# Performance work log

Hardware: AMD Instinct MI355X
Metric: run time of the kernel (lower is better)

## Reference

```python
import jax, jax.numpy as jnp
from jax import lax
import numpy as np

D_MODEL = 1024
BATCH = 8
SEQ = 4096
DEPTH = 2

CHUNK = 64
NORM_EPS = 1e-5

RWKV_HEAD_DIM = 64
RWKV_WIDTH = D_MODEL
RWKV_HEADS = RWKV_WIDTH // RWKV_HEAD_DIM
RWKV_DECAY_RANK = 64
RWKV_ICL_RANK = 64
RWKV_GATE_RANK = 160
RWKV_GN_EPS = 64e-5

HGRN_HEAD_DIM = 128
HGRN_WIDTH = D_MODEL
HGRN_HEADS = HGRN_WIDTH // HGRN_HEAD_DIM

SSM_WIDTH = 2 * D_MODEL
SSM_HEAD_DIM = 64
SSM_HEADS = SSM_WIDTH // SSM_HEAD_DIM
SSM_GROUPS = 4
SSM_HEADS_PER_GROUP = SSM_HEADS // SSM_GROUPS
SSM_STATE = 128
SSM_CONV_WIDTH = 4
SSM_CONV_DIM = SSM_WIDTH + 2 * SSM_GROUPS * SSM_STATE

N_BRANCHES = 3
FFN_HIDDEN = ((8 * D_MODEL + 3 * 256 - 1) // (3 * 256)) * 256

RWKV_COLS = 3 * RWKV_WIDTH + RWKV_DECAY_RANK + RWKV_ICL_RANK + RWKV_GATE_RANK
HGRN_COLS = 4 * HGRN_WIDTH
SSM_COLS = SSM_WIDTH + SSM_CONV_DIM + SSM_HEADS
GATE_COLS = N_BRANCHES * D_MODEL
OFF_HGRN = RWKV_COLS
OFF_SSM = OFF_HGRN + HGRN_COLS
OFF_GATE = OFF_SSM + SSM_COLS
IN_COLS = OFF_GATE + GATE_COLS


def rmsnorm(x, gain):
    xf = x.astype(jnp.float32)
    y = xf * lax.rsqrt(jnp.mean(xf * xf, axis=-1, keepdims=True) + NORM_EPS)
    return (y * gain.astype(jnp.float32)).astype(x.dtype)


def to_chunks(t):
    b, s = t.shape[:2]
    return jnp.swapaxes(t.reshape(b, s // CHUNK, CHUNK, *t.shape[2:]), 0, 1)


def from_chunks(t):
    n, b = t.shape[:2]
    return jnp.swapaxes(t, 0, 1).reshape(b, n * CHUNK, *t.shape[3:])


def causal_mask():
    return jnp.tril(jnp.ones((CHUNK, CHUNK), dtype=bool))


def rwkv7_mixer(u, mu, w0, w_up, a0, a_up, g_up, k_k, k_a, r_k, gn_w, gn_b):
    b, s, _ = u.shape
    f32 = jnp.float32
    hd = (RWKV_HEADS, RWKV_HEAD_DIM)
    u_prev = jnp.pad(u, ((0, 0), (1, 0), (0, 0)))[:, :-1]
    u = u + (u_prev - u) * mu
    bounds = np.cumsum([RWKV_WIDTH, RWKV_WIDTH, RWKV_WIDTH, RWKV_DECAY_RANK, RWKV_ICL_RANK]).tolist()
    r, k, v, xw, xa, xg = jnp.split(u, bounds, axis=-1)
    log_w = -jnp.exp(-jax.nn.softplus(-(w0 + jnp.tanh(xw) @ w_up)) - 0.5)
    a = jax.nn.sigmoid(a0 + xa @ a_up)
    g = jax.nn.sigmoid(xg) @ g_up
    heads = lambda t: t.astype(f32).reshape(b, s, *hd)
    r, k, v, a, log_w = heads(r), heads(k), heads(v), heads(a), heads(log_w)
    kk = k * k_k.astype(f32).reshape(hd)
    kk = kk / jnp.maximum(jnp.sqrt(jnp.sum(kk * kk, axis=-1, keepdims=True)), 1e-12)
    k = k * (1.0 + (a - 1.0) * k_a.astype(f32).reshape(hd))

    def step(state, inp):
        r_t, w_t, k_t, v_t, ka_t, kb_t = inp
        sa = jnp.einsum('bhvk,bhk->bhv', state, ka_t)
        state = (state * w_t[:, :, None, :] + sa[..., None] * kb_t[:, :, None, :]
                 + v_t[..., None] * k_t[:, :, None, :])
        return state, jnp.einsum('bhvk,bhk->bhv', state, r_t)

    xs = tuple(jnp.moveaxis(t, 1, 0) for t in (r, jnp.exp(log_w), k, v, -kk, kk * a))
    state0 = jnp.zeros((b, RWKV_HEADS, RWKV_HEAD_DIM, RWKV_HEAD_DIM), f32)
    _, o = lax.scan(step, state0, xs)
    o = jnp.moveaxis(o, 0, 1)
    mean = jnp.mean(o, axis=-1, keepdims=True)
    var = jnp.mean(jnp.square(o - mean), axis=-1, keepdims=True)
    o = (o - mean) * lax.rsqrt(var + RWKV_GN_EPS) * gn_w.astype(f32).reshape(hd) + gn_b.astype(f32).reshape(hd)
    o = o + jnp.sum(r * k * r_k.astype(f32), axis=-1, keepdims=True) * v
    return o.reshape(b, s, RWKV_WIDTH).astype(u.dtype) * g


def hgrn2_mixer(u, lb, gn_w):
    b, s, _ = u.shape
    f32 = jnp.float32
    hd = (HGRN_HEADS, HGRN_HEAD_DIM)
    q, f_pre, i, g = jnp.split(u, 4, axis=-1)
    heads = lambda t: t.astype(f32).reshape(b, s, *hd)
    lb = lb.astype(f32).reshape(hd)
    log_f = jnp.logaddexp(jnp.log(lb), jnp.log1p(-lb) + jax.nn.log_sigmoid(heads(f_pre)))
    k = -jnp.expm1(log_f)
    q = jax.nn.silu(heads(q))
    v = heads(i)
    mask = causal_mask()[None, :, :, None, None]

    def step(state, inp):
        q_c, k_c, v_c, lf_c = inp
        cum = jnp.cumsum(lf_c, axis=1)
        decay = jnp.exp(jnp.where(mask, cum[:, :, None] - cum[:, None, :], -jnp.inf))
        scores = jnp.einsum('bthd,btshd,bshd->bths', q_c, decay, k_c)
        o = (jnp.einsum('bths,bshv->bthv', scores, v_c)
             + jnp.einsum('bthd,bhdv->bthv', q_c * jnp.exp(cum), state))
        last = cum[:, -1]
        state = (jnp.exp(last)[..., None] * state
                 + jnp.einsum('bshd,bshv->bhdv', k_c * jnp.exp(last[:, None] - cum), v_c))
        return state, o

    state0 = jnp.zeros((b, HGRN_HEADS, HGRN_HEAD_DIM, HGRN_HEAD_DIM), f32)
    _, o = lax.scan(step, state0, tuple(to_chunks(t) for t in (q, k, v, log_f)))
    o = from_chunks(o)
    o = o * lax.rsqrt(jnp.mean(o * o, axis=-1, keepdims=True) + NORM_EPS) * gn_w.astype(f32).reshape(hd)
    return o.reshape(b, s, HGRN_WIDTH).astype(u.dtype) * jax.nn.sigmoid(g)


def mamba2_mixer(u, conv_w, conv_b, dt_bias, a_log, d_skip, gn_w):
    b, s, _ = u.shape
    f32 = jnp.float32
    gh = (SSM_GROUPS, SSM_HEADS_PER_GROUP)
    z, xbc, dt = jnp.split(u, [SSM_WIDTH, SSM_WIDTH + SSM_CONV_DIM], axis=-1)
    xpad = jnp.pad(xbc, ((0, 0), (SSM_CONV_WIDTH - 1, 0), (0, 0)))
    conv = conv_b + sum(xpad[:, j:j + s] * conv_w[:, j] for j in range(SSM_CONV_WIDTH))
    xbc = jax.nn.silu(conv)
    x, bm, cm = jnp.split(xbc, [SSM_WIDTH, SSM_WIDTH + SSM_GROUPS * SSM_STATE], axis=-1)
    x = x.astype(f32).reshape(b, s, *gh, SSM_HEAD_DIM)
    bm = bm.astype(f32).reshape(b, s, SSM_GROUPS, SSM_STATE)
    cm = cm.astype(f32).reshape(b, s, SSM_GROUPS, SSM_STATE)
    dt = jax.nn.softplus(dt.astype(f32) + dt_bias.astype(f32)).reshape(b, s, *gh)
    log_a = dt * (-jnp.exp(a_log.astype(f32))).reshape(gh)
    mask = causal_mask()[None, :, :, None, None]

    def step(state, inp):
        x_c, b_c, c_c, dt_c, la_c = inp
        cum = jnp.cumsum(la_c, axis=1)
        decay = jnp.exp(jnp.where(mask, cum[:, :, None] - cum[:, None, :], -jnp.inf))
        cb = jnp.einsum('btgn,bsgn->btsg', c_c, b_c)
        y = jnp.einsum('btsg,btsgh,bsgh,bsghp->btghp', cb, decay, dt_c, x_c)
        y = y + jnp.einsum('btgn,bghpn->btghp', c_c, state) * jnp.exp(cum)[..., None]
        last = cum[:, -1]
        w_s = jnp.exp(last[:, None] - cum) * dt_c
        state = (jnp.exp(last)[..., None, None] * state
                 + jnp.einsum('bsgn,bsgh,bsghp->bghpn', b_c, w_s, x_c))
        return state, y

    state0 = jnp.zeros((b, *gh, SSM_HEAD_DIM, SSM_STATE), f32)
    _, y = lax.scan(step, state0, tuple(to_chunks(t) for t in (x, bm, cm, dt, log_a)))
    y = from_chunks(y) + d_skip.astype(f32).reshape(*gh, 1) * x
    y = y.reshape(b, s, SSM_WIDTH) * jax.nn.silu(z.astype(f32))
    y = y.reshape(b, s, SSM_GROUPS, SSM_WIDTH // SSM_GROUPS)
    y = y * lax.rsqrt(jnp.mean(y * y, axis=-1, keepdims=True) + NORM_EPS)
    return (y.reshape(b, s, SSM_WIDTH) * gn_w.astype(f32)).astype(u.dtype)


def setup_inputs(seed: int = 0) -> dict:
    key = jax.random.key(seed)
    ks = iter(jax.random.split(key, 40))
    L, D = DEPTH, D_MODEL
    nrm = lambda shape, scale: scale * jax.random.normal(next(ks), shape, jnp.float32)
    unif = lambda shape, lo, hi: jax.random.uniform(next(ks), shape, jnp.float32, lo, hi)
    x = nrm((BATCH, SEQ, D), 1.0)
    norm_mix = 1.0 + nrm((L, D), 0.02)
    w_in = nrm((L, D, IN_COLS), D ** -0.5)
    rwkv_mu = unif((L, RWKV_COLS), 0.0, 1.0)
    rwkv_w0 = unif((L, RWKV_WIDTH), -4.0, 0.0)
    rwkv_w_up = nrm((L, RWKV_DECAY_RANK, RWKV_WIDTH), 0.5 * RWKV_DECAY_RANK ** -0.5)
    rwkv_a0 = nrm((L, RWKV_WIDTH), 0.5)
    rwkv_a_up = nrm((L, RWKV_ICL_RANK, RWKV_WIDTH), 0.5 * RWKV_ICL_RANK ** -0.5)
    rwkv_g_up = nrm((L, RWKV_GATE_RANK, RWKV_WIDTH), RWKV_GATE_RANK ** -0.5)
    rwkv_k_k = 0.85 + nrm((L, RWKV_WIDTH), 0.02)
    rwkv_k_a = 1.0 + nrm((L, RWKV_WIDTH), 0.02)
    rwkv_r_k = nrm((L, RWKV_HEADS, RWKV_HEAD_DIM), 0.1)
    rwkv_gn_w = 1.0 + nrm((L, RWKV_WIDTH), 0.02)
    rwkv_gn_b = nrm((L, RWKV_WIDTH), 0.02)
    hgrn_lb_logits = nrm((L, HGRN_WIDTH), 0.5)
    hgrn_gn_w = 1.0 + nrm((L, HGRN_WIDTH), 0.02)
    ssm_conv_w = nrm((L, SSM_CONV_DIM, SSM_CONV_WIDTH), SSM_CONV_WIDTH ** -0.5)
    ssm_conv_b = nrm((L, SSM_CONV_DIM), 0.02)
    dt0 = jnp.exp(unif((L, SSM_HEADS), float(np.log(1e-3)), float(np.log(1e-1))))
    ssm_dt_bias = dt0 + jnp.log(-jnp.expm1(-dt0))
    ssm_a_log = jnp.log(unif((L, SSM_HEADS), 1.0, 16.0))
    ssm_d = 1.0 + nrm((L, SSM_HEADS), 0.1)
    ssm_gn_w = 1.0 + nrm((L, SSM_WIDTH), 0.02)
    w_branch = jnp.concatenate([nrm((L, RWKV_WIDTH, D), RWKV_WIDTH ** -0.5),
                                nrm((L, HGRN_WIDTH, D), HGRN_WIDTH ** -0.5),
                                nrm((L, SSM_WIDTH, D), SSM_WIDTH ** -0.5)], axis=1)
    w_out = nrm((L, D, D), D ** -0.5)
    norm_ffn = 1.0 + nrm((L, D), 0.02)
    w_ffn_in = nrm((L, D, 2 * FFN_HIDDEN), D ** -0.5)
    w_ffn_out = nrm((L, FFN_HIDDEN, D), FFN_HIDDEN ** -0.5)
    norm_final = 1.0 + nrm((D,), 0.02)
    return {'x': x, 'norm_mix': norm_mix, 'w_in': w_in,
            'rwkv_mu': rwkv_mu, 'rwkv_w0': rwkv_w0, 'rwkv_w_up': rwkv_w_up, 'rwkv_a0': rwkv_a0,
            'rwkv_a_up': rwkv_a_up, 'rwkv_g_up': rwkv_g_up, 'rwkv_k_k': rwkv_k_k, 'rwkv_k_a': rwkv_k_a,
            'rwkv_r_k': rwkv_r_k, 'rwkv_gn_w': rwkv_gn_w, 'rwkv_gn_b': rwkv_gn_b,
            'hgrn_lb_logits': hgrn_lb_logits, 'hgrn_gn_w': hgrn_gn_w,
            'ssm_conv_w': ssm_conv_w, 'ssm_conv_b': ssm_conv_b, 'ssm_dt_bias': ssm_dt_bias,
            'ssm_a_log': ssm_a_log, 'ssm_d': ssm_d, 'ssm_gn_w': ssm_gn_w,
            'w_branch': w_branch, 'w_out': w_out, 'norm_ffn': norm_ffn,
            'w_ffn_in': w_ffn_in, 'w_ffn_out': w_ffn_out, 'norm_final': norm_final}

# ... rest of the reference not shown
```

## Files before the change

### kernel.hip

```cpp
#include <hip/hip_runtime.h>
#include <hip/hip_cooperative_groups.h>
#include <stdint.h>
#include <stdio.h>
namespace cg = cooperative_groups;

typedef unsigned short u16;
using bf16x8 = __attribute__((ext_vector_type(8))) short;
using f32x4  = __attribute__((ext_vector_type(4))) float;
using u32x4 = __attribute__((ext_vector_type(4))) unsigned int;
using u32x2 = __attribute__((ext_vector_type(2))) unsigned int;

#define DM 1024
#define SEQ 4096
#define TTOK 32768
#define SL 512
#define NSEG 8
#define RS 4096
#define NTHR 256
#ifndef SCANPROBE
#define SCANPROBE 0
#endif

constexpr size_t al(size_t x) { return (x + 255) & ~(size_t)255; }
constexpr size_t WIN = 0;
constexpr size_t WWUP = WIN + (size_t)15872 * 1024;
constexpr size_t WAUP = WWUP + 65536;
constexpr size_t WGUP = WAUP + 65536;
constexpr size_t WBR = WGUP + 196608;
constexpr size_t WOUT = WBR + 4194304;
constexpr size_t WFFI = WOUT + 1048576;
constexpr size_t WFFO = WFFI + 5767168;
constexpr size_t W_LAYER = WFFO + 2883584;
constexpr size_t O_W = 0;
constexpr size_t O_H = al(O_W + 2 * W_LAYER * 2);
constexpr size_t O_URW = al(O_H + (size_t)RS * 1024 * 2);
constexpr size_t O_HQ = al(O_URW + (size_t)8 * 513 * 3456 * 2);
constexpr size_t O_HV = al(O_HQ + (size_t)RS * 1024 * 2);
constexpr size_t O_HG = al(O_HV + (size_t)RS * 1024 * 2);
constexpr size_t O_HW = al(O_HG + (size_t)RS * 1024 * 2);
constexpr size_t O_SZ = al(O_HW + (size_t)RS * 1024 * 4);
constexpr size_t O_SXBC = al(O_SZ + (size_t)RS * 2048 * 2);
constexpr size_t O_SDT = al(O_SXBC + (size_t)8 * 515 * 3072 * 2);
constexpr size_t O_SWD = al(O_SDT + (size_t)RS * 32 * 4);
constexpr size_t O_GATES = al(O_SWD + (size_t)RS * 32 * 4);
constexpr size_t O_LAW = al(O_GATES + (size_t)RS * 3072 * 2);
constexpr size_t O_LAA = al(O_LAW + (size_t)RS * 64 * 2);
constexpr size_t O_LAG = al(O_LAA + (size_t)RS * 64 * 2);
constexpr size_t O_SX2 = al(O_LAG + (size_t)RS * 192 * 2);
constexpr size_t O_RWW = al(O_SX2 + (size_t)RS * 3072 * 2);
constexpr size_t O_RWA = al(O_RWW + (size_t)RS * 1024 * 4);
constexpr size_t O_RWG = al(O_RWA + (size_t)RS * 1024 * 2);
constexpr size_t O_PR = al(O_RWG + (size_t)RS * 1024 * 2);
constexpr size_t O_PK = al(O_PR + (size_t)RS * 1024 * 2);
constexpr size_t O_PV = al(O_PK + (size_t)RS * 1024 * 2);
constexpr size_t O_PKA = al(O_PV + (size_t)RS * 1024 * 2);
constexpr size_t O_PKB = al(O_PKA + (size_t)RS * 1024 * 2);
constexpr size_t O_BONUS = al(O_PKB + (size_t)RS * 1024 * 2);
constexpr size_t O_SO = al(O_BONUS + (size_t)RS * 16 * 4);
constexpr size_t O_Y = al(O_SO + (size_t)RS * 4096 * 4);
constexpr size_t O_MERGED = al(O_Y + (size_t)RS * 4096 * 2);
constexpr size_t O_STRW = al(O_MERGED + (size_t)RS * 1024 * 2);
constexpr size_t O_STHG = al(O_STRW + (size_t)128 * 64 * 64 * 4);
constexpr size_t O_STSS = al(O_STHG + (size_t)64 * 128 * 128 * 4);
constexpr size_t O_END = al(O_STSS + (size_t)256 * 64 * 128 * 4);
constexpr size_t O_H2 = O_H;
constexpr size_t O_HID = al(O_H2 + (size_t)TTOK * 1024 * 2);
constexpr size_t O_END2 = al(O_HID + (size_t)TTOK * 2816 * 2);
constexpr size_t O_HK = O_END;
constexpr size_t O_GATES2 = al(O_HK + (size_t)RS * 1024 * 2);
constexpr size_t O_BAR = al(O_GATES2 + (size_t)RS * 3072 * 2);
static_assert(O_BAR + 16384 <= (size_t)536870912, "ws overflow");
static_assert(O_END2 <= (size_t)536870912, "ws overflow2");

#define LAS __attribute__((address_space(3)))
struct Params { const float* in[28]; float* out; char* ws; };
typedef const __attribute__((address_space(4))) Params* PP;

enum { PH_WCONV = 0, PH_NORM1, PH_INPROJ, PH_ELEM, PH_LORA, PH_RPREP, PH_SCAN, PH_POST, PH_MERGE, PH_OUT,
       PH_NORM2, PH_FFI, PH_FFO, PH_FINAL };

__device__ __forceinline__ float bf2f(u16 u) { return __uint_as_float(((unsigned)u) << 16); }
__device__ __forceinline__ u16 f2bf(float f) { unsigned u = __float_as_uint(f); u += 0x7fffu + ((u >> 16) & 1u); return (u16)(u >> 16); }
__device__ __forceinline__ float sigm(float x) { return 1.f / (1.f + __expf(-x)); }
__device__ __forceinline__ float wave_sum(float x) {
#pragma unroll
  for (int o = 32; o; o >>= 1) x += __shfl_xor(x, o);
  return x;
}
__device__ __forceinline__ f32x4 cvt4(u32x2 v) {
  f32x4 r; r.x = __uint_as_float(v.x << 16); r.y = __uint_as_float(v.x & 0xffff0000u);
  r.z = __uint_as_float(v.y << 16); r.w = __uint_as_float(v.y & 0xffff0000u); return r;
}
template <int CTRL> __device__ __forceinline__ float dppf(float x) {
// ... 29 lines not shown
__device__ __forceinline__ void tconv(const float* __restrict__ src, int K, int Nsrc, u16* __restrict__ dst, int Kpad, int Npad,
                      int kind, int bid, int nb, char* smem) {
  float(*tile)[65] = (float(*)[65])smem;
  const int tn = Npad >> 6, tk = Kpad >> 6, tid = tidx();
  for (int t = bid; t < tn * tk; t += nb) {
    const int n0 = (t % tn) << 6, k0 = (t / tn) << 6;
    const int nn4 = (tid & 15) * 4, c = remap_col(kind, n0 + nn4, Nsrc);
#pragma unroll
    for (int i = 0; i < 4; i++) {
      const int kk = (tid >> 4) + 16 * i, k = k0 + kk;
      f32x4 v = (f32x4){0.f, 0.f, 0.f, 0.f};
      if (k < K && c >= 0) v = *(const f32x4*)(src + (size_t)k * Nsrc + c);
      tile[kk][nn4] = v[0]; tile[kk][nn4 + 1] = v[1]; tile[kk][nn4 + 2] = v[2]; tile[kk][nn4 + 3] = v[3];
    }
    __syncthreads();
#pragma unroll
    for (int i = 0; i < 8; i++) {
      const int n2 = (tid >> 5) + 8 * i, kk = (tid & 31) * 2;
      *(unsigned*)(dst + (size_t)(n0 + n2) * Kpad + k0 + kk) = pk2(tile[kk][n2], tile[kk + 1][n2]);
    }
    __syncthreads();
  }
}
__device__ __forceinline__ void ph_wconv(PP p, int bid, int nb, char* smem) {
  for (int l = 0; l < 2; l++) {
    u16* W = (u16*)(p->ws + O_W) + (size_t)l * W_LAYER;
    tconv(p->in[2] + (size_t)l * 1024 * 15680, 1024, 15680, W + WIN, 1024, 15872, 1, bid, nb, smem);
    tconv(p->in[5] + (size_t)l * 64 * 1024, 64, 1024, W + WWUP, 64, 1024, 0, bid, nb, smem);
    tconv(p->in[7] + (size_t)l * 64 * 1024, 64, 1024, W + WAUP, 64, 1024, 0, bid, nb, smem);
    tconv(p->in[8] + (size_t)l * 160 * 1024, 160, 1024, W + WGUP, 192, 1024, 0, bid, nb, smem);
    tconv(p->in[22] + (size_t)l * 4096 * 1024, 4096, 1024, W + WBR, 4096, 1024, 0, bid, nb, smem);
    tconv(p->in[23] + (size_t)l * 1024 * 1024, 1024, 1024, W + WOUT, 1024, 1024, 0, bid, nb, smem);
    tconv(p->in[25] + (size_t)l * 1024 * 5632, 1024, 5632, W + WFFI, 1024, 5632, 2, bid, nb, smem);
    tconv(p->in[26] + (size_t)l * 2816 * 1024, 2816, 1024, W + WFFO, 2816, 1024, 0, bid, nb, smem);
  }
}

__device__ __forceinline__ void rmsnorm_rows(const float* __restrict__ xs, const float* __restrict__ gain, u16* dst, float* dstf,
                             int nrows, int mode, int seg, int bid, int nb) {
  const int lane = tidx() & 63, wv = tidx() >> 6;
  for (int r = bid * 4 + wv; r < nrows; r += nb * 4) {
    size_t srow = (mode == 0) ? ((size_t)(r >> 9) * SEQ + seg * SL + (r & 511)) : (size_t)r;
    const float4* xp = (const float4*)(xs + srow * DM);
    float4 v[4]; float ss = 0.f;
#pragma unroll
    for (int i = 0; i < 4; i++) { v[i] = xp[lane + 64 * i]; ss += v[i].x * v[i].x + v[i].y * v[i].y + v[i].z * v[i].z + v[i].w * v[i].w; }
    ss = wave_sum(ss);
    float rstd = rsqrtf(ss * (1.f / DM) + 1e-5f);
#pragma unroll
// ... 71 lines not shown
  RD_A(fa0, 0)
#pragma unroll 1
  for (int kt = 0; kt < nkt; kt += 2) {
    KSTEP(fa0, fa1, kt)
    KSTEP(fa1, fa0, kt + 1)
  }
  RAW_BARRIER();
}
#define ACC_ZERO(acc) { _Pragma("unroll") for (int i = 0; i < (int)(sizeof(acc) / sizeof(acc[0])); i++) _Pragma("unroll") for (int j = 0; j < 4; j++) acc[i][j] = (f32x4){0.f, 0.f, 0.f, 0.f}; }
#define EPI_LOOP(BODY) { constexpr int MI_ = (int)(sizeof(acc) / sizeof(acc[0])); const int lane_ = tidx() & 63, wave_ = tidx() >> 6, wm_ = wave_ >> 1, wn_ = wave_ & 1; \
  _Pragma("unroll") for (int i = 0; i < MI_; i++) { _Pragma("unroll") for (int j = 0; j < 4; j++) { \
    const int row = m0 + wm_ * (MI_ * 16) + i * 16 + (lane_ & 15); const int col = n0 + wn_ * 64 + j * 16 + (lane_ >> 4) * 4; const f32x4 v = acc[i][j]; BODY } \
    asm volatile("" ::: "memory"); } }
#define EPI_LOOP2(LOAD, STORE) { constexpr int MI_ = (int)(sizeof(acc) / sizeof(acc[0])); const int lane_ = tidx() & 63, wave_ = tidx() >> 6, wm_ = wave_ >> 1, wn_ = wave_ & 1; \
  _Pragma("unroll") for (int i = 0; i < MI_; i++) { f32x4 l0[4], l1[4]; \
    _Pragma("unroll") for (int j = 0; j < 4; j++) { \
      const int row = m0 + wm_ * (MI_ * 16) + i * 16 + (lane_ & 15); const int col = n0 + wn_ * 64 + j * 16 + (lane_ >> 4) * 4; LOAD } \
    asm volatile("" ::: "memory"); \
    _Pragma("unroll") for (int j = 0; j < 4; j++) { \
      const int row = m0 + wm_ * (MI_ * 16) + i * 16 + (lane_ & 15); const int col = n0 + wn_ * 64 + j * 16 + (lane_ >> 4) * 4; const f32x4 v = acc[i][j]; STORE } \
    asm volatile("" ::: "memory"); } }
#define COLJ(j) (n0 + ((tidx() >> 6) & 1) * 64 + (j) * 16 + ((tidx() & 63) >> 4) * 4)
__device__ __forceinline__ void ph_inproj(PP p, int layer, int seg, int bid, int nb, char* smem) {
  const u16* W = (const u16*)(p->ws + O_W) + (size_t)layer * W_LAYER + WIN;
  const u16* H = (const u16*)(p->ws + O_H);
  u16* urw = (u16*)(p->ws + O_URW); u16* hq = (u16*)(p->ws + O_HQ); u16* hv = (u16*)(p->ws + O_HV); u16* hg = (u16*)(p->ws + O_HG);
  float* hw = (float*)(p->ws + O_HW); u16* hk = (u16*)(p->ws + O_HK); u16* sz = (u16*)(p->ws + O_SZ); u16* sxbc = (u16*)(p->ws + O_SXBC);
  float* sdt = (float*)(p->ws + O_SDT); u16* gates = (u16*)(p->ws + ((seg & 1) ? O_GATES2 : O_GATES));
  const float* lbl = p->in[14];
  const float* dtb = p->in[18] + layer * 32;
  for (int t = bid; t < 16 * 124; t += nb) {
    const int m0 = (t & 15) * 256, n0 = (t >> 4) * 128;
    f32x4 acc[8][4]; ACC_ZERO(acc);
    gemm_kloop(H + (size_t)m0 * 1024, 1024, W + (size_t)n0 * 1024, 1024, 32, acc, smem);
    if (n0 < 3456) {
      EPI_LOOP({ if (col < 3360) *(u32x2*)(urw + ((size_t)((row >> 9) * 513 + 1 + (row & 511))) * 3456 + col) = pack4v(v); })
    } else if (n0 < 7552) {
      const int which = (n0 - 3456) >> 10;
      if (which == 0) { EPI_LOOP({ int cc = (col - 3456) & 1023; *(u32x2*)(hq + (size_t)row * 1024 + cc) = pack4v(v * sigm4(v)); }) }
      else if (which == 1) {
        f32x4 lbj[4];
#pragma unroll
        for (int j = 0; j < 4; j++) {
          int cc = (COLJ(j) - 3456) & 1023;
          f32x4 l0 = *(const f32x4*)(lbl + cc), l1 = *(const f32x4*)(lbl + 1024 + cc);
#pragma unroll
          for (int e = 0; e < 4; e++) lbj[j][e] = layer == 0 ? 0.f : 1.f / (1.f + __expf(l0[e] - l1[e]));
        }
        EPI_LOOP({ int cc = (col - 3456) & 1023; const f32x4 lb = lbj[j];
                   f32x4 sg = sigm4(v); f32x4 w = lb + (1.f - lb) * sg; f32x4 lf;
// ... 19 lines not shown
      EPI_LOOP({ int c = col - 12800; *(u32x2*)(gates + (size_t)row * 3072 + c) = pack4v(sigm4(v)); })
    }
  }
}

__device__ __forceinline__ void ph_elem(PP p, int layer, int seg, int bid, int nb) {
  const u16* urw = (const u16*)(p->ws + O_URW);
  const float* mu = p->in[3] + layer * 3360;
  u16* law = (u16*)(p->ws + O_LAW); u16* laa = (u16*)(p->ws + O_LAA); u16* lag = (u16*)(p->ws + O_LAG);
  const int gt = bid * NTHR + tidx(), gs = nb * NTHR;
#pragma unroll 1
  for (int idx = gt; idx < RS * 80; idx += gs) {
    const int r = idx / 80, gq = idx - r * 80;
    if (gq >= 72) { u32x2 z; z.x = 0; z.y = 0; *(u32x2*)(lag + (size_t)r * 192 + 160 + (gq - 72) * 4) = z; continue; }
    const int col = 3072 + gq * 4;
    const size_t ro = (size_t)((r >> 9) * 513 + 1 + (r & 511)) * 3456;
    f32x4 cur = cvt4(*(const u32x2*)(urw + ro + col)), prv = cvt4(*(const u32x2*)(urw + ro - 3456 + col));
    f32x4 m4 = *(const f32x4*)(mu + col);
    f32x4 val = cur + (prv - cur) * m4;
    if (gq < 16) *(u32x2*)(law + (size_t)r * 64 + gq * 4) = pack4(tanhf(val[0]), tanhf(val[1]), tanhf(val[2]), tanhf(val[3]));
    else if (gq < 32) *(u32x2*)(laa + (size_t)r * 64 + (gq - 16) * 4) = pack4(val[0], val[1], val[2], val[3]);
    else *(u32x2*)(lag + (size_t)r * 192 + (gq - 32) * 4) = pack4(sigm(val[0]), sigm(val[1]), sigm(val[2]), sigm(val[3]));
  }
  const u16* sxbc = (const u16*)(p->ws + O_SXBC); u16* sx2 = (u16*)(p->ws + O_SX2);
  const float* cw = p->in[16] + (size_t)layer * 3072 * 4; const float* cb = p->in[17] + layer * 3072;
#pragma unroll 1
  for (int idx = gt; idx < (RS / 4) * 384; idx += gs) {
    const int rb = idx / 384, cg = idx - rb * 384, r = rb * 4, ch = cg * 8;
    const size_t ro = (size_t)((r >> 9) * 515 + (r & 511)) * 3072 + ch;
    u32x4 xin[7];
#pragma unroll
    for (int j = 0; j < 7; j++) xin[j] = *(const u32x4*)(sxbc + ro + (size_t)j * 3072);
    f32x4 w4[8];
#pragma unroll
    for (int c = 0; c < 8; c++) w4[c] = *(const f32x4*)(cw + (size_t)(ch + c) * 4);
    f32x4 b0 = *(const f32x4*)(cb + ch), b1 = *(const f32x4*)(cb + ch + 4);
#pragma unroll
    for (int rr = 0; rr < 4; rr++) {
      float o[8];
#pragma unroll
      for (int c = 0; c < 8; c++) {
        float acc = c < 4 ? b0[c] : b1[c - 4];
#pragma unroll
        for (int j = 0; j < 4; j++) {
          const unsigned wd = xin[rr + j][c >> 1];
          const float xv = (c & 1) ? __uint_as_float(wd & 0xffff0000u) : __uint_as_float(wd << 16);
          acc = fmaf(xv, w4[c][j], acc);
        }
        o[c] = acc * sigm(acc);
      }
      u32x4 ov; ov.x = pk2(o[0], o[1]); ov.y = pk2(o[2], o[3]); ov.z = pk2(o[4], o[5]); ov.w = pk2(o[6], o[7]);
      *(u32x4*)(sx2 + (size_t)(r + rr) * 3072 + ch) = ov;
    }
  }
}

__device__ __forceinline__ void ph_lora(PP p, int layer, int bid, int nb, char* smem) {
  const u16* W = (const u16*)(p->ws + O_W) + (size_t)layer * W_LAYER;
  float* rww = (float*)(p->ws + O_RWW); u16* rwa = (u16*)(p->ws + O_RWA); u16* rwg = (u16*)(p->ws + O_RWG);
  const float* w0 = p->in[4] + layer * 1024; const float* a0 = p->in[6] + layer * 1024;
  for (int t = bid; t < 3 * 256; t += nb) {
    const int job = t >> 8, tt = t & 255, m0 = (tt & 31) * 128, n0 = (tt >> 5) * 128;
    f32x4 acc[4][4]; ACC_ZERO(acc);
    if (job == 0) {
      gemm_kloop((const u16*)(p->ws + O_LAW) + (size_t)m0 * 64, 64, W + WWUP + (size_t)n0 * 64, 64, 2, acc, smem);
      f32x4 pj[4];
#pragma unroll
      for (int j = 0; j < 4; j++) pj[j] = *(const f32x4*)(w0 + COLJ(j));
      EPI_LOOP({ f32x4 sg = sigm4(pj[j] + v); f32x4 o; o[0] = __expf(-0.60653066f * sg[0]); o[1] = __expf(-0.60653066f * sg[1]); o[2] = __expf(-0.60653066f * sg[2]); o[3] = __expf(-0.60653066f * sg[3]);
                 *(f32x4*)(rww + (size_t)row * 1024 + col) = o; })
    } else if (job == 1) {
      gemm_kloop((const u16*)(p->ws + O_LAA) + (size_t)m0 * 64, 64, W + WAUP + (size_t)n0 * 64, 64, 2, acc, smem);
      f32x4 pj[4];
#pragma unroll
      for (int j = 0; j < 4; j++) pj[j] = *(const f32x4*)(a0 + COLJ(j));
      EPI_LOOP({ *(u32x2*)(rwa + (size_t)row * 1024 + col) = pack4v(sigm4(pj[j] + v)); })
    } else {
      gemm_kloop((const u16*)(p->ws + O_LAG) + (size_t)m0 * 192, 192, W + WGUP + (size_t)n0 * 192, 192, 6, acc, smem);
      EPI_LOOP({ *(u32x2*)(rwg + (size_t)row * 1024 + col) = pack4v(v); })
    }
  }
// ... 340 lines not shown
        else gm = *(const f32x4*)(gam + d0 + 4 * g);
#pragma unroll
        for (int vt = 0; vt < 2; vt++) accS[dt2][vt] *= gm;
#pragma unroll
        for (int a2 = 0; a2 < 2; a2++) {
          bf16x8 ak = *(const bf16x8*)(KH + (d0 + c) * KHLD + 32 * a2 + 8 * g);
#pragma unroll
          for (int vt = 0; vt < 2; vt++) {
            bf16x8 bv = *(const bf16x8*)(VT + (16 * vt + c) * KHLD + 32 * a2 + 8 * g);
            accS[dt2][vt] = __builtin_amdgcn_mfma_f32_16x16x32_bf16(ak, bv, accS[dt2][vt], 0, 0, 0);
          }
        }
      }
    }
    __syncthreads();
  }
  if (save)
#pragma unroll
  for (int i = 0; i < 2; i++)
#pragma unroll
    for (int j = 0; j < 2; j++) *(f32x4*)(a.state + (size_t)((i * 2 + j) * 256 + tid) * 4) = accS[i][j];
}

__device__ __forceinline__ void chunk_dispatch(PP p, int layer, int ct, bool first, bool save, char* smem) {
  float* so = (float*)(p->ws + O_SO);
  ChunkArgs a;
  if (ct < 256) {
    const int vs = ct & 3, h = (ct >> 2) & 7, b = ct >> 5;
    const size_t ro = (size_t)b * SL * 1024 + h * 128;
    a.q = (const u16*)(p->ws + O_HQ) + ro; a.k = (const u16*)(p->ws + O_HK) + ro; a.v = (const u16*)(p->ws + O_HV) + ro + vs * 32;
    a.lf = (const float*)(p->ws + O_HW) + ro; a.o = so + (size_t)b * SL * 4096 + 1024 + h * 128 + vs * 32;
    a.state = (float*)(p->ws + O_STHG) + (size_t)ct * 4096; a.ld = 1024; a.ldlf = 1024; a.expA = 0.f;
    chunk_task<false>(a, first, save, smem);
  } else {
    const int t2 = ct - 256, vs = t2 & 1, hd = (t2 >> 1) & 31, b = t2 >> 6, g = hd >> 3;
    const u16* x2 = (const u16*)(p->ws + O_SX2) + (size_t)b * SL * 3072;
    a.q = x2 + 2560 + g * 128; a.k = x2 + 2048 + g * 128; a.v = x2 + hd * 64 + vs * 32;
    a.lf = (const float*)(p->ws + O_SDT) + (size_t)b * SL * 32 + hd; a.o = so + (size_t)b * SL * 4096 + 2048 + hd * 64 + vs * 32;
    a.state = (float*)(p->ws + O_STSS) + (size_t)t2 * 4096; a.ld = 3072; a.ldlf = 32; a.expA = __expf(p->in[19][layer * 32 + hd]);
    chunk_task<true>(a, first, save, smem);
  }
}
__device__ __forceinline__ void rwkv_dispatch(PP p, int task, bool first, bool save, char* smem) {
  float* so = (float*)(p->ws + O_SO);
  ScanArgs a;
  const int h = task & 15, b = task >> 4;
  const size_t ro = (size_t)b * SL * 1024 + h * 64;
  a.pr = (const u16*)(p->ws + O_PR) + ro; a.pk = (const u16*)(p->ws + O_PK) + ro; a.pka = (const u16*)(p->ws + O_PKA) + ro; a.pkb = (const u16*)(p->ws + O_PKB) + ro;
  a.pv = (const u16*)(p->ws + O_PV) + ro; a.pw = (const float*)(p->ws + O_RWW) + ro; a.pvs = nullptr;
  a.po = so + (size_t)b * SL * 4096 + h * 64; a.state = (float*)(p->ws + O_STRW) + (size_t)(b * 16 + h) * 4096;
  a.sr = a.sk = a.sab = a.sv = a.sw = 1024; a.svs = 0; a.so = 4096;
  __builtin_amdgcn_s_setprio(3);
  scan_task<64, true, false, false, 4>(a, first, save, smem);
  __builtin_amdgcn_s_setprio(0);
}
template <int BR> __device__ __forceinline__ void merge_tile(PP p, int layer, int seg, int t, char* smem);
__device__ __forceinline__ void merge_item(PP p, int layer, int seg, int t, char* smem);
__device__ __forceinline__ void ph_scan(PP p, int layer, int seg, int bid, int nb, char* smem, volatile LAS unsigned* bw) {
  const bool first = (seg == 0);
  unsigned* ctr = (unsigned*)(p->ws + O_BAR) + 3520;
  const unsigned base = (unsigned)(layer * NSEG + seg) * (unsigned)(1024 + nb);
  if (bid < 128) { rwkv_dispatch(p, bid, first, true, smem); __syncthreads(); }
#pragma unroll 1
  for (;;) {
    if (tidx() == 0) *bw = __hip_atomic_fetch_add(ctr, 1u, __ATOMIC_RELAXED, __HIP_MEMORY_SCOPE_AGENT);
    __syncthreads();
    const unsigned it = *bw - base;
    __syncthreads();
    if (it >= 1024u) break;
    if (it < 256u) { if (seg > 0) merge_item(p, layer, seg - 1, (int)it, smem); }
    else chunk_dispatch(p, layer, (int)it - 256, first, true, smem);
    __syncthreads();
  }
}

__device__ __forceinline__ void ph_post(PP p, int layer, int bid, int nb) {
  const float* so = (const float*)(p->ws + O_SO); u16* y = (u16*)(p->ws + O_Y);
  const int lane = tidx() & 63, wv = tidx() >> 6;
  {
    u16* urw = (u16*)(p->ws + O_URW);
    const int gt = bid * NTHR + tidx(), gs = nb * NTHR;
    for (int idx = gt; idx < 8 * 3456; idx += gs) { int b = idx / 3456, c = idx - b * 3456; urw[(size_t)(b * 513) * 3456 + c] = urw[(size_t)(b * 513 + 512) * 3456 + c]; }
  }
  const u16* pv = (const u16*)(p->ws + O_PV); const u16* rwg = (const u16*)(p->ws + O_RWG); const float* bonus = (const float*)(p->ws + O_BONUS);
  const float* gnw = p->in[12] + layer * 1024; const float* gnb = p->in[13] + layer * 1024;
  const u16* hg = (const u16*)(p->ws + O_HG); const float* hgn = p->in[15] + layer * 1024;
  const u16* sx2 = (const u16*)(p->ws + O_SX2); const u16* sz = (const u16*)(p->ws + O_SZ);
  const float* dsk = p->in[20] + layer * 32; const float* sgn = p->in[21] + layer * 2048;
#pragma unroll 1
  for (int task = bid * 4 + wv; task < RS * 12; task += nb * 4) {
    const int r = task / 12, s = task - r * 12;
    if (s < 4) {
      const int col = s * 256 + lane * 4;
      f32x4 o = *(const f32x4*)(so + (size_t)r * 4096 + col);
      const float mean = red16(o[0] + o[1] + o[2] + o[3]) * (1.f / 64.f);
      f32x4 d = o - mean;
      const float var = red16(d[0] * d[0] + d[1] * d[1] + d[2] * d[2] + d[3] * d[3]) * (1.f / 64.f);
      f32x4 on = d * rsqrtf(var + 64e-5f) * *(const f32x4*)(gnw + col) + *(const f32x4*)(gnb + col);
      on += bonus[r * 16 + (col >> 6)] * cvt4(*(const u32x2*)(pv + (size_t)r * 1024 + col));
      on *= cvt4(*(const u32x2*)(rwg + (size_t)r * 1024 + col));
      *(u32x2*)(y + (size_t)r * 4096 + col) = pack4(on[0], on[1], on[2], on[3]);
    } else if (s < 8) {
      const int c = (s - 4) * 256 + lane * 4;
      f32x4 o = *(const f32x4*)(so + (size_t)r * 4096 + 1024 + c);
      float ss = red16(o[0] * o[0] + o[1] * o[1] + o[2] * o[2] + o[3] * o[3]);
      ss += __shfl_xor(ss, 16);
      const float rstd = rsqrtf(ss * (1.f / 128.f) + 1e-5f);
      f32x4 on = o * rstd * *(const f32x4*)(hgn + c) * cvt4(*(const u32x2*)(hg + (size_t)r * 1024 + c));
      *(u32x2*)(y + (size_t)r * 4096 + 1024 + c) = pack4(on[0], on[1], on[2], on[3]);
    } else {
      const int g = s - 8, ch = g * 512 + lane * 8;
      f32x4 o0 = *(const f32x4*)(so + (size_t)r * 4096 + 2048 + ch), o1 = *(const f32x4*)(so + (size_t)r * 4096 + 2048 + ch + 4);
      u32x4 xr = *(const u32x4*)(sx2 + (size_t)r * 3072 + ch), zr = *(const u32x4*)(sz + (size_t)r * 2048 + ch);
      u32x2 t0; t0.x = xr.x; t0.y = xr.y; u32x2 t1; t1.x = xr.z; t1.y = xr.w;
      u32x2 z0; z0.x = zr.x; z0.y = zr.y; u32x2 z1; z1.x = zr.z; z1.y = zr.w;
      const float dk = dsk[ch >> 6];
      f32x4 y0 = (o0 + dk * cvt4(t0)) * cvt4(z0), y1 = (o1 + dk * cvt4(t1)) * cvt4(z1);
      float ss = y0[0] * y0[0] + y0[1] * y0[1] + y0[2] * y0[2] + y0[3] * y0[3] + y1[0] * y1[0] + y1[1] * y1[1] + y1[2] * y1[2] + y1[3] * y1[3];
      ss = red16(ss); ss += __shfl_xor(ss, 16); ss += __shfl_xor(ss, 32);
      const float rstd = rsqrtf(ss * (1.f / 512.f) + 1e-5f);
      y0 = y0 * rstd * *(const f32x4*)(sgn + ch); y1 = y1 * rstd * *(const f32x4*)(sgn + ch + 4);
      u32x4 ov; ov.x = pk2(y0[0], y0[1]); ov.y = pk2(y0[2], y0[3]); ov.z = pk2(y1[0], y1[1]); ov.w = pk2(y1[2], y1[3]);
      *(u32x4*)(y + (size_t)r * 4096 + 2048 + ch) = ov;
    }
  }
}

#define MT_ROW(row) ((size_t)(((row) >> 9) * 515 + 3 + ((row) & 511)) * 1536)
template <int BR>
__device__ __forceinline__ void merge_tile(PP p, int layer, int seg, int t, char* smem) {
  const u16* W = (const u16*)(p->ws + O_W) + (size_t)layer * W_LAYER + WBR;
  const u16* Y = (const u16*)(p->ws + O_Y); const u16* gp = (const u16*)(p->ws + ((seg & 1) ? O_GATES2 : O_GATES)) + BR * 1024; u16* mg = (u16*)(p->ws + O_MERGED);
  float* mt = (float*)(p->ws + O_SXBC);
  constexpr int k0 = BR * 1024, nkt = BR == 2 ? 64 : 32;
  const int m0 = (t & 31) * 128, n0 = (t >> 5) * 128;
  f32x4 acc[4][4]; ACC_ZERO(acc);
  gemm_kloop(Y + (size_t)m0 * 4096 + k0, 4096, W + (size_t)n0 * 4096 + k0, 4096, nkt, acc, smem);
  EPI_LOOP2({ l0[j] = cvt4(*(const u32x2*)(gp + (size_t)row * 3072 + col)); if (BR > 0) l1[j] = *(const f32x4*)(mt + MT_ROW(row) + col); else l1[j] = f4z(); },
            { const f32x4 gsum = l1[j] + l0[j] * v; if (BR < 2) *(f32x4*)(mt + MT_ROW(row) + col) = gsum; else *(u32x2*)(mg + (size_t)row * 1024 + col) = pack4v(gsum); })
}
__device__ __forceinline__ void merge_item(PP p, int layer, int seg, int t, char* smem) {
  merge_tile<0>(p, layer, seg, t, smem);
  merge_tile<1>(p, layer, seg, t, smem);
  merge_tile<2>(p, layer, seg, t, smem);
}
__device__ __forceinline__ void ph_merge(PP p, int layer, int seg, int bid, int nb, char* smem) {
#pragma unroll 1
  for (int t = bid; t < 256; t += nb) merge_item(p, layer, seg, t, smem);
}
__device__ __forceinline__ void ph_out(PP p, int layer, int seg, int bid, int nb, char* smem) {
  const u16* W = (const u16*)(p->ws + O_W) + (size_t)layer * W_LAYER + WOUT;
  const u16* mg = (const u16*)(p->ws + O_MERGED);
  const float* xs = layer == 0 ? p->in[0] : p->out;
  for (int t = bid; t < 256; t += nb) {
    const int m0 = (t & 31) * 128, n0 = (t >> 5) * 128;
    f32x4 acc[4][4]; ACC_ZERO(acc);
    gemm_kloop(mg + (size_t)m0 * 1024, 1024, W + (size_t)n0 * 1024, 1024, 32, acc, smem);
    EPI_LOOP2({ size_t gr = (size_t)(row >> 9) * SEQ + seg * SL + (row & 511); l0[j] = *(const f32x4*)(xs + gr * 1024 + col); },
              { size_t gr = (size_t)(row >> 9) * SEQ + seg * SL + (row & 511); *(f32x4*)(p->out + gr * 1024 + col) = l0[j] + v; })
  }
}
__device__ __forceinline__ void ph_ffi(PP p, int layer, int bid, int nb, char* smem) {
  const u16* W = (const u16*)(p->ws + O_W) + (size_t)layer * W_LAYER + WFFI;
  const u16* H2 = (const u16*)(p->ws + O_H2); u16* hid = (u16*)(p->ws + O_HID);
  for (int t = bid; t < 128 * 44; t += nb) {
    const int m0 = (t & 127) * 256, n0 = (t >> 7) * 128;
    f32x4 acc[8][4]; ACC_ZERO(acc);
    gemm_kloop(H2 + (size_t)m0 * 1024, 1024, W + (size_t)n0 * 1024, 1024, 32, acc, smem);
    const int lane = tidx() & 63, wave = tidx() >> 6, wm = wave >> 1, wn = wave & 1;
#pragma unroll
    for (int i = 0; i < 8; i++)
#pragma unroll
      for (int j = 0; j < 4; j += 2) {
        const int row = m0 + wm * 128 + i * 16 + (lane & 15);
        const int ng = n0 + wn * 64 + j * 16 + (lane >> 4) * 4;
        const int hc = (ng >> 5) * 16 + (ng & 15);
        const f32x4 g = acc[i][j], u = acc[i][j + 1];
        *(u32x2*)(hid + (size_t)row * 2816 + hc) = pack4v(g * sigm4(g) * u);
      }
  }
}
__device__ __forceinline__ void ph_ffo(PP p, int layer, int bid, int nb, char* smem) {
  const u16* W = (const u16*)(p->ws + O_W) + (size_t)layer * W_LAYER + WFFO;
  const u16* hid = (const u16*)(p->ws + O_HID);
  for (int t = bid; t < 128 * 8; t += nb) {
    const int m0 = (t & 127) * 256, n0 = (t >> 7) * 128;
    f32x4 acc[8][4]; ACC_ZERO(acc);
    gemm_kloop(hid + (size_t)m0 * 2816, 2816, W + (size_t)n0 * 2816, 2816, 88, acc, smem);
    float* outp = p->out;
    EPI_LOOP2({ l0[j] = *(const f32x4*)(outp + (size_t)row * 1024 + col); }, { *(f32x4*)(outp + (size_t)row * 1024 + col) = l0[j] + v; })
  }
}

__device__ __forceinline__ void ph_norm1(PP p, int layer, int seg, int bid, int nb) {
  if (seg == 0) {
    u16* urw = (u16*)(p->ws + O_URW); u16* sxbc = (u16*)(p->ws + O_SXBC);
    const int gt = bid * NTHR + tidx(), gs = nb * NTHR;
    for (int idx = gt; idx < 8 * 3456; idx += gs) { int b = idx / 3456, c = idx - b * 3456; urw[(size_t)(b * 513) * 3456 + c] = 0; }
    for (int idx = gt; idx < 8 * 9216; idx += gs) { int b = idx / 9216, c = idx - b * 9216; sxbc[(size_t)(b * 515) * 3072 + c] = 0; }
  }
  rmsnorm_rows(layer == 0 ? p->in[0] : p->out, p->in[1] + layer * 1024, (u16*)(p->ws + O_H), nullptr, RS, 0, seg, bid, nb);
}

#define XB_TMO      128
#define XB_XCNT(j)  (256  + 64 * (j))
#define XB_XSUB(j)  (1280 + 64 * (j))
// ... 55 lines not shown
  __syncthreads();
}

#define SMEM_BYTES 73728
#ifndef SCANPROBE
#define SCANPROBE 0
#endif
#ifndef PHMASK
#define PHMASK 0xFFFF
#endif
#ifndef DBLMASK
#define DBLMASK 0
#endif
#define RUN(idx, call) { if ((PHMASK >> (idx)) & 1) { if ((DBLMASK >> (idx)) & 1) { call; __syncthreads(); } call; } }
__global__ void __launch_bounds__(NTHR, 2) mega(Params p_) {
  __shared__ __attribute__((aligned(1024))) char smem[SMEM_BYTES + 16];
  uint4& xb_words = *(uint4*)(smem + SMEM_BYTES);
  cg::grid_group grid = cg::this_grid();
  if (threadIdx.x == 0) xb_words = make_uint4(0u, 0u, 0u, 0u);
  __syncthreads();
  XcdBarrier xb = xcd_barrier_post((unsigned*)(p_.ws + O_BAR), (volatile LAS unsigned*)&xb_words);
  {
    PP p = (PP)__builtin_amdgcn_kernarg_segment_ptr();
    RUN(0, ph_wconv(p, blockIdx.x, gridDim.x, smem))
  }
  if (p_.out == nullptr) grid.sync();
  xcd_barrier(xb);
#pragma unroll 1
  for (int pc = 0; pc < 151; pc++) {
    PP p = (PP)__builtin_amdgcn_kernarg_segment_ptr();
    asm volatile("" : "+s"(p));
    int bid = blockIdx.x, nb = gridDim.x;
    asm volatile("" : "+s"(bid), "+s"(nb));
    const int l = pc / 75, q = pc - l * 75;
    bool did = true;
    if (pc == 150) {
      RUN(13, rmsnorm_rows(p->out, p->in[27], nullptr, p->out, TTOK, 2, 0, bid, nb))
      did = false;
    } else if (q >= 72) {
      if (q == 72) RUN(10, rmsnorm_rows(p->out, p->in[24] + l * 1024, (u16*)(p->ws + O_H2), nullptr, TTOK, 1, 0, bid, nb))
      else if (q == 73) RUN(11, ph_ffi(p, l, bid, nb, smem))
      else RUN(12, ph_ffo(p, l, bid, nb, smem))
    } else {
      const int sg = q / 9, st = q - sg * 9;
      switch (st) {
        case 0: if (sg == 0) RUN(1, ph_norm1(p, l, 0, bid, nb)) else did = false; break;
        case 1: RUN(2, ph_inproj(p, l, sg, bid, nb, smem)) break;
        case 2: RUN(3, ph_elem(p, l, sg, bid, nb)) if (sg + 1 < NSEG) RUN(1, ph_norm1(p, l, sg + 1, bid, nb)) break;
        case 3: RUN(4, ph_lora(p, l, bid, nb, smem)) break;
        case 4: RUN(5, ph_rprep(p, l, bid, nb)) break;
        case 5: ph_scan(p, l, sg, bid, nb, smem, ((volatile LAS unsigned*)&xb_words) + 2); break;
        case 6: RUN(7, ph_post(p, l, bid, nb)) if (sg > 0) RUN(9, ph_out(p, l, sg - 1, bid, nb, smem)) break;
        case 7: if (sg == NSEG - 1) RUN(8, ph_merge(p, l, sg, bid, nb, smem)) else did = false; break;
        default: if (sg == NSEG - 1) RUN(9, ph_out(p, l, sg, bid, nb, smem)) else did = false; break;
      }
    }
    if (did) xcd_barrier(xb);
  }
}

extern "C" void kernel_launch(void* const* d_in, const int* in_sizes, int n_in, void* d_out, int out_size, void* d_ws,
                              size_t ws_size, hipStream_t stream) {
  Params p{};
  for (int i = 0; i < 28; i++) p.in[i] = (const float*)d_in[i];
  p.out = (float*)d_out; p.ws = (char*)d_ws;
  static int grid_blocks = 0;
  if (!grid_blocks) {
    int dev = 0, cus = 0, per_cu = 0;
    hipGetDevice(&dev);
    hipDeviceGetAttribute(&cus, hipDeviceAttributeMultiprocessorCount, dev);
    hipOccupancyMaxActiveBlocksPerMultiprocessor(&per_cu, mega, NTHR, 0);
    if (per_cu > 2) per_cu = 2;
    if (per_cu < 1) per_cu = 1;
    grid_blocks = cus * per_cu;
  }
// ... 6 lines not shown
```

Before: 10.78 ms.

## Defer post/out phases into next segment's inproj step and convert weights per layer

Moves the per-segment post-processing and output projection out of their own barrier-separated steps. They now run alongside the next segment's input projection, with blocks split in opposite orders to balance load. Intermediate buffers (hg, sz, sx2) are double-buffered by segment parity so the two segments do not collide, and the urw carry copy moves into the scan phase. Weight conversion now handles one layer at a time into a single buffer, with layer 1 converted at the start of that layer. This drops several grid barriers per segment at the cost of extra workspace and a serialized weight conversion in the middle of the run.

```diff
diff --git a/kernel.hip b/kernel.hip
--- a/kernel.hip
+++ b/kernel.hip
@@ -32,7 +32,7 @@
 constexpr size_t WFFO = WFFI + 5767168;
 constexpr size_t W_LAYER = WFFO + 2883584;
 constexpr size_t O_W = 0;
-constexpr size_t O_H = al(O_W + 2 * W_LAYER * 2);
+constexpr size_t O_H = al(O_W + W_LAYER * 2);
 constexpr size_t O_URW = al(O_H + (size_t)RS * 1024 * 2);
 constexpr size_t O_HQ = al(O_URW + (size_t)8 * 513 * 3456 * 2);
 constexpr size_t O_HV = al(O_HQ + (size_t)RS * 1024 * 2);
@@ -68,7 +68,10 @@
 constexpr size_t O_END2 = al(O_HID + (size_t)TTOK * 2816 * 2);
 constexpr size_t O_HK = O_END;
 constexpr size_t O_GATES2 = al(O_HK + (size_t)RS * 1024 * 2);
-constexpr size_t O_BAR = al(O_GATES2 + (size_t)RS * 3072 * 2);
+constexpr size_t O_HG2 = al(O_GATES2 + (size_t)RS * 3072 * 2);
+constexpr size_t O_SZ2 = al(O_HG2 + (size_t)RS * 1024 * 2);
+constexpr size_t O_SX22 = al(O_SZ2 + (size_t)RS * 2048 * 2);
+constexpr size_t O_BAR = al(O_SX22 + (size_t)RS * 3072 * 2);
 static_assert(O_BAR + 16384 <= (size_t)536870912, "ws overflow");
 static_assert(O_END2 <= (size_t)536870912, "ws overflow2");
 
@@ -144,9 +147,9 @@
     __syncthreads();
   }
 }
-__device__ __forceinline__ void ph_wconv(PP p, int bid, int nb, char* smem) {
-  for (int l = 0; l < 2; l++) {
-    u16* W = (u16*)(p->ws + O_W) + (size_t)l * W_LAYER;
+__device__ __forceinline__ void ph_wconv(PP p, int l, int bid, int nb, char* smem) {
+  {
+    u16* W = (u16*)(p->ws + O_W);
     tconv(p->in[2] + (size_t)l * 1024 * 15680, 1024, 15680, W + WIN, 1024, 15872, 1, bid, nb, smem);
     tconv(p->in[5] + (size_t)l * 64 * 1024, 64, 1024, W + WWUP, 64, 1024, 0, bid, nb, smem);
     tconv(p->in[7] + (size_t)l * 64 * 1024, 64, 1024, W + WAUP, 64, 1024, 0, bid, nb, smem);
@@ -264,10 +267,10 @@
     asm volatile("" ::: "memory"); } }
 #define COLJ(j) (n0 + ((tidx() >> 6) & 1) * 64 + (j) * 16 + ((tidx() & 63) >> 4) * 4)
 __device__ __forceinline__ void ph_inproj(PP p, int layer, int seg, int bid, int nb, char* smem) {
-  const u16* W = (const u16*)(p->ws + O_W) + (size_t)layer * W_LAYER + WIN;
+  const u16* W = (const u16*)(p->ws + O_W) + WIN;
   const u16* H = (const u16*)(p->ws + O_H);
-  u16* urw = (u16*)(p->ws + O_URW); u16* hq = (u16*)(p->ws + O_HQ); u16* hv = (u16*)(p->ws + O_HV); u16* hg = (u16*)(p->ws + O_HG);
-  float* hw = (float*)(p->ws + O_HW); u16* hk = (u16*)(p->ws + O_HK); u16* sz = (u16*)(p->ws + O_SZ); u16* sxbc = (u16*)(p->ws + O_SXBC);
+  u16* urw = (u16*)(p->ws + O_URW); u16* hq = (u16*)(p->ws + O_HQ); u16* hv = (u16*)(p->ws + O_HV); u16* hg = (u16*)(p->ws + ((seg & 1) ? O_HG2 : O_HG));
+  float* hw = (float*)(p->ws + O_HW); u16* hk = (u16*)(p->ws + O_HK); u16* sz = (u16*)(p->ws + ((seg & 1) ? O_SZ2 : O_SZ)); u16* sxbc = (u16*)(p->ws + O_SXBC);
   float* sdt = (float*)(p->ws + O_SDT); u16* gates = (u16*)(p->ws + ((seg & 1) ? O_GATES2 : O_GATES));
   const float* lbl = p->in[14];
   const float* dtb = p->in[18] + layer * 32;
@@ -333,7 +336,7 @@
     else if (gq < 32) *(u32x2*)(laa + (size_t)r * 64 + (gq - 16) * 4) = pack4(val[0], val[1], val[2], val[3]);
     else *(u32x2*)(lag + (size_t)r * 192 + (gq - 32) * 4) = pack4(sigm(val[0]), sigm(val[1]), sigm(val[2]), sigm(val[3]));
   }
-  const u16* sxbc = (const u16*)(p->ws + O_SXBC); u16* sx2 = (u16*)(p->ws + O_SX2);
+  const u16* sxbc = (const u16*)(p->ws + O_SXBC); u16* sx2 = (u16*)(p->ws + ((seg & 1) ? O_SX22 : O_SX2));
   const float* cw = p->in[16] + (size_t)layer * 3072 * 4; const float* cb = p->in[17] + layer * 3072;
 #pragma unroll 1
   for (int idx = gt; idx < (RS / 4) * 384; idx += gs) {
@@ -367,7 +370,7 @@
 }
 
 __device__ __forceinline__ void ph_lora(PP p, int layer, int bid, int nb, char* smem) {
-  const u16* W = (const u16*)(p->ws + O_W) + (size_t)layer * W_LAYER;
+  const u16* W = (const u16*)(p->ws + O_W);
   float* rww = (float*)(p->ws + O_RWW); u16* rwa = (u16*)(p->ws + O_RWA); u16* rwg = (u16*)(p->ws + O_RWG);
   const float* w0 = p->in[4] + layer * 1024; const float* a0 = p->in[6] + layer * 1024;
   for (int t = bid; t < 3 * 256; t += nb) {
@@ -754,7 +757,7 @@
     for (int j = 0; j < 2; j++) *(f32x4*)(a.state + (size_t)((i * 2 + j) * 256 + tid) * 4) = accS[i][j];
 }
 
-__device__ __forceinline__ void chunk_dispatch(PP p, int layer, int ct, bool first, bool save, char* smem) {
+__device__ __forceinline__ void chunk_dispatch(PP p, int layer, int seg, int ct, bool first, bool save, char* smem) {
   float* so = (float*)(p->ws + O_SO);
   ChunkArgs a;
   if (ct < 256) {
@@ -766,7 +769,7 @@
     chunk_task<false>(a, first, save, smem);
   } else {
     const int t2 = ct - 256, vs = t2 & 1, hd = (t2 >> 1) & 31, b = t2 >> 6, g = hd >> 3;
-    const u16* x2 = (const u16*)(p->ws + O_SX2) + (size_t)b * SL * 3072;
+    const u16* x2 = (const u16*)(p->ws + ((seg & 1) ? O_SX22 : O_SX2)) + (size_t)b * SL * 3072;
     a.q = x2 + 2560 + g * 128; a.k = x2 + 2048 + g * 128; a.v = x2 + hd * 64 + vs * 32;
     a.lf = (const float*)(p->ws + O_SDT) + (size_t)b * SL * 32 + hd; a.o = so + (size_t)b * SL * 4096 + 2048 + hd * 64 + vs * 32;
     a.state = (float*)(p->ws + O_STSS) + (size_t)t2 * 4096; a.ld = 3072; a.ldlf = 32; a.expA = __expf(p->in[19][layer * 32 + hd]);
@@ -792,6 +795,11 @@
   const bool first = (seg == 0);
   unsigned* ctr = (unsigned*)(p->ws + O_BAR) + 3520;
   const unsigned base = (unsigned)(layer * NSEG + seg) * (unsigned)(1024 + nb);
+  {
+    u16* urw = (u16*)(p->ws + O_URW);
+    const int gt = bid * NTHR + tidx(), gs = nb * NTHR;
+    for (int idx = gt; idx < 8 * 3456; idx += gs) { int b = idx / 3456, c = idx - b * 3456; urw[(size_t)(b * 513) * 3456 + c] = urw[(size_t)(b * 513 + 512) * 3456 + c]; }
+  }
   if (bid < 128) { rwkv_dispatch(p, bid, first, true, smem); __syncthreads(); }
 #pragma unroll 1
   for (;;) {
@@ -801,23 +809,18 @@
     __syncthreads();
     if (it >= 1024u) break;
     if (it < 256u) { if (seg > 0) merge_item(p, layer, seg - 1, (int)it, smem); }
-    else chunk_dispatch(p, layer, (int)it - 256, first, true, smem);
+    else chunk_dispatch(p, layer, seg, (int)it - 256, first, true, smem);
     __syncthreads();
   }
 }
 
-__device__ __forceinline__ void ph_post(PP p, int layer, int bid, int nb) {
+__device__ __forceinline__ void ph_post(PP p, int layer, int seg, int bid, int nb) {
   const float* so = (const float*)(p->ws + O_SO); u16* y = (u16*)(p->ws + O_Y);
   const int lane = tidx() & 63, wv = tidx() >> 6;
-  {
-    u16* urw = (u16*)(p->ws + O_URW);
-    const int gt = bid * NTHR + tidx(), gs = nb * NTHR;
-    for (int idx = gt; idx < 8 * 3456; idx += gs) { int b = idx / 3456, c = idx - b * 3456; urw[(size_t)(b * 513) * 3456 + c] = urw[(size_t)(b * 513 + 512) * 3456 + c]; }
-  }
   const u16* pv = (const u16*)(p->ws + O_PV); const u16* rwg = (const u16*)(p->ws + O_RWG); const float* bonus = (const float*)(p->ws + O_BONUS);
   const float* gnw = p->in[12] + layer * 1024; const float* gnb = p->in[13] + layer * 1024;
-  const u16* hg = (const u16*)(p->ws + O_HG); const float* hgn = p->in[15] + layer * 1024;
-  const u16* sx2 = (const u16*)(p->ws + O_SX2); const u16* sz = (const u16*)(p->ws + O_SZ);
+  const u16* hg = (const u16*)(p->ws + ((seg & 1) ? O_HG2 : O_HG)); const float* hgn = p->in[15] + layer * 1024;
+  const u16* sx2 = (const u16*)(p->ws + ((seg & 1) ? O_SX22 : O_SX2)); const u16* sz = (const u16*)(p->ws + ((seg & 1) ? O_SZ2 : O_SZ));
   const float* dsk = p->in[20] + layer * 32; const float* sgn = p->in[21] + layer * 2048;
 #pragma unroll 1
   for (int task = bid * 4 + wv; task < RS * 12; task += nb * 4) {
@@ -861,7 +864,7 @@
 #define MT_ROW(row) ((size_t)(((row) >> 9) * 515 + 3 + ((row) & 511)) * 1536)
 template <int BR>
 __device__ __forceinline__ void merge_tile(PP p, int layer, int seg, int t, char* smem) {
-  const u16* W = (const u16*)(p->ws + O_W) + (size_t)layer * W_LAYER + WBR;
+  const u16* W = (const u16*)(p->ws + O_W) + WBR;
   const u16* Y = (const u16*)(p->ws + O_Y); const u16* gp = (const u16*)(p->ws + ((seg & 1) ? O_GATES2 : O_GATES)) + BR * 1024; u16* mg = (u16*)(p->ws + O_MERGED);
   float* mt = (float*)(p->ws + O_SXBC);
   constexpr int k0 = BR * 1024, nkt = BR == 2 ? 64 : 32;
@@ -881,7 +884,7 @@
   for (int t = bid; t < 256; t += nb) merge_item(p, layer, seg, t, smem);
 }
 __device__ __forceinline__ void ph_out(PP p, int layer, int seg, int bid, int nb, char* smem) {
-  const u16* W = (const u16*)(p->ws + O_W) + (size_t)layer * W_LAYER + WOUT;
+  const u16* W = (const u16*)(p->ws + O_W) + WOUT;
   const u16* mg = (const u16*)(p->ws + O_MERGED);
   const float* xs = layer == 0 ? p->in[0] : p->out;
   for (int t = bid; t < 256; t += nb) {
@@ -893,7 +896,7 @@
   }
 }
 __device__ __forceinline__ void ph_ffi(PP p, int layer, int bid, int nb, char* smem) {
-  const u16* W = (const u16*)(p->ws + O_W) + (size_t)layer * W_LAYER + WFFI;
+  const u16* W = (const u16*)(p->ws + O_W) + WFFI;
   const u16* H2 = (const u16*)(p->ws + O_H2); u16* hid = (u16*)(p->ws + O_HID);
   for (int t = bid; t < 128 * 44; t += nb) {
     const int m0 = (t & 127) * 256, n0 = (t >> 7) * 128;
@@ -913,7 +916,7 @@
   }
 }
 __device__ __forceinline__ void ph_ffo(PP p, int layer, int bid, int nb, char* smem) {
-  const u16* W = (const u16*)(p->ws + O_W) + (size_t)layer * W_LAYER + WFFO;
+  const u16* W = (const u16*)(p->ws + O_W) + WFFO;
   const u16* hid = (const u16*)(p->ws + O_HID);
   for (int t = bid; t < 128 * 8; t += nb) {
     const int m0 = (t & 127) * 256, n0 = (t >> 7) * 128;
@@ -1015,7 +1018,7 @@
   XcdBarrier xb = xcd_barrier_post((unsigned*)(p_.ws + O_BAR), (volatile LAS unsigned*)&xb_words);
   {
     PP p = (PP)__builtin_amdgcn_kernarg_segment_ptr();
-    RUN(0, ph_wconv(p, blockIdx.x, gridDim.x, smem))
+    RUN(0, ph_wconv(p, 0, blockIdx.x, gridDim.x, smem))
   }
   if (p_.out == nullptr) grid.sync();
   xcd_barrier(xb);
@@ -1037,13 +1040,17 @@
     } else {
       const int sg = q / 9, st = q - sg * 9;
       switch (st) {
-        case 0: if (sg == 0) RUN(1, ph_norm1(p, l, 0, bid, nb)) else did = false; break;
-        case 1: RUN(2, ph_inproj(p, l, sg, bid, nb, smem)) break;
+        case 0: if (sg == 0) { if (l > 0) RUN(0, ph_wconv(p, l, bid, nb, smem)) RUN(1, ph_norm1(p, l, 0, bid, nb)) } else did = false; break;
+        case 1:
+          if (bid * 2 < nb) { if (sg > 0) RUN(7, ph_post(p, l, sg - 1, bid, nb)) RUN(2, ph_inproj(p, l, sg, bid, nb, smem)) }
+          else { RUN(2, ph_inproj(p, l, sg, bid, nb, smem)) if (sg > 0) RUN(7, ph_post(p, l, sg - 1, bid, nb)) }
+          if (sg > 1) RUN(9, ph_out(p, l, sg - 2, bid, nb, smem))
+          break;
         case 2: RUN(3, ph_elem(p, l, sg, bid, nb)) if (sg + 1 < NSEG) RUN(1, ph_norm1(p, l, sg + 1, bid, nb)) break;
         case 3: RUN(4, ph_lora(p, l, bid, nb, smem)) break;
         case 4: RUN(5, ph_rprep(p, l, bid, nb)) break;
         case 5: ph_scan(p, l, sg, bid, nb, smem, ((volatile LAS unsigned*)&xb_words) + 2); break;
-        case 6: RUN(7, ph_post(p, l, bid, nb)) if (sg > 0) RUN(9, ph_out(p, l, sg - 1, bid, nb, smem)) break;
+        case 6: if (sg == NSEG - 1) { RUN(7, ph_post(p, l, sg, bid, nb)) RUN(9, ph_out(p, l, sg - 1, bid, nb, smem)) } else did = false; break;
         case 7: if (sg == NSEG - 1) RUN(8, ph_merge(p, l, sg, bid, nb, smem)) else did = false; break;
         default: if (sg == NSEG - 1) RUN(9, ph_out(p, l, sg, bid, nb, smem)) else did = false; break;
       }
```

Measured after the change: 10.63 ms. Within noise of the previous version (-1.4%).
